# Kernel optimization log

Hardware: AMD Instinct MI355X
Metric: run time of the kernel (lower is better)

Reference implementation:

```python
"""Two layers of a chunk-causal hybrid streaming-encoder trunk.

Each layer: h = RMSNorm_pre(x); one combined input projection of h feeds three parallel
token mixers (A: chunked gMLP spatial gating, B: multi-head latent attention with a
decoupled rotary key, C: RG-LRU recurrence after a width-4 causal depthwise conv), each
multiplied by its own SiLU gate path, projected to D_MODEL, merged by per-channel sigmoid
gates (also columns of the combined projection), passed through one output projection,
RMSNorm_post, and added to the residual.

Input  x: (BATCH, SEQ, D_MODEL) float32.  Output: (BATCH, SEQ, D_MODEL).
All per-layer parameters are stacked along a leading DEPTH axis.
"""
import math
import jax, jax.numpy as jnp
from jax import lax
import numpy as np


D_MODEL = 1024
BATCH = 8
SEQ = 2048
DEPTH = 2

CHUNK = 64
EPS = 1e-6

GM_WIDTH = 1024
GM_GROUPS = 4
GM_BLOCK = 128

MLA_HEADS = 8
MLA_NOPE = 128
MLA_ROPE = 64
MLA_VDIM = 128
MLA_QK_DIM = MLA_NOPE + MLA_ROPE
MLA_Q_RANK = 384
MLA_KV_RANK = 256
MLA_WIDTH = MLA_HEADS * MLA_VDIM
ROPE_THETA = 10000.0
Q_BLOCK = 128

LRU_WIDTH = 1280
LRU_BLOCKS = 16
LRU_BW = LRU_WIDTH // LRU_BLOCKS
LRU_C = 8.0
CONV_W = 4

IN_SIZES = (GM_WIDTH, GM_WIDTH, GM_WIDTH, MLA_Q_RANK, MLA_KV_RANK, MLA_ROPE, MLA_WIDTH,
            LRU_WIDTH, LRU_WIDTH, D_MODEL, D_MODEL, D_MODEL)
N_IN = sum(IN_SIZES)


def _split_points():
    return [int(s) for s in np.cumsum(IN_SIZES)[:-1]]


def rmsnorm(x, g):
    xf = x.astype(jnp.float32)
    y = xf * lax.rsqrt(jnp.mean(xf * xf, axis=-1, keepdims=True) + EPS)
    return (y * g.astype(jnp.float32)).astype(x.dtype)


def layernorm(x, g, b):
    xf = x.astype(jnp.float32)
    mu = jnp.mean(xf, axis=-1, keepdims=True)
    var = jnp.mean(jnp.square(xf - mu), axis=-1, keepdims=True)
    y = (xf - mu) * lax.rsqrt(var + EPS)
    return (y * g.astype(jnp.float32) + b.astype(jnp.float32)).astype(x.dtype)


def rope(t, cos, sin):
    half = t.shape[-1] // 2
    t1, t2 = t[..., :half], t[..., half:]
    return jnp.concatenate([t1 * cos - t2 * sin, t2 * cos + t1 * sin], axis=-1)


def gmlp_spatial(u, v, ln_g, ln_b, ws, bs):
    B, S, _ = v.shape
    v = layernorm(v, ln_g, ln_b)
    vb = v.reshape(B, S // GM_BLOCK, GM_BLOCK, GM_GROUPS, GM_WIDTH // GM_GROUPS)
    idx = jnp.arange(GM_BLOCK)
    mask = (idx[None, :] // CHUNK) <= (idx[:, None] // CHUNK)
    ws_m = jnp.where(mask[None], ws, jnp.zeros_like(ws))
    sv = jnp.einsum('gij,bnjgc->bnigc', ws_m, vb) + bs.T[None, None, :, :, None]
    return u * sv.reshape(B, S, GM_WIDTH)


def mla_attention(c_q, c_kv, k_rope_in, q_norm_g, w_uq, kv_norm_g, w_ukv):
    B, S, _ = c_q.shape
    H = MLA_HEADS
    q = (rmsnorm(c_q, q_norm_g) @ w_uq).reshape(B, S, H, MLA_QK_DIM)
    kv = (rmsnorm(c_kv, kv_norm_g) @ w_ukv).reshape(B, S, H, MLA_NOPE + MLA_VDIM)
    q_nope, q_rope = q[..., :MLA_NOPE], q[..., MLA_NOPE:]
    k_nope, v = kv[..., :MLA_NOPE], kv[..., MLA_NOPE:]

    pos = jnp.arange(S, dtype=jnp.float32)
    inv_freq = ROPE_THETA ** (-jnp.arange(0, MLA_ROPE, 2, dtype=jnp.float32) / MLA_ROPE)
    ang = pos[:, None] * inv_freq[None, :]
    cos = jnp.cos(ang).astype(q.dtype)
    sin = jnp.sin(ang).astype(q.dtype)
    q_rope = rope(q_rope, cos[None, :, None, :], sin[None, :, None, :])
    k_rope = rope(k_rope_in, cos[None], sin[None])

    q = jnp.concatenate([q_nope, q_rope], axis=-1)
    k = jnp.concatenate([k_nope, jnp.broadcast_to(k_rope[:, :, None, :], (B, S, H, MLA_ROPE))], axis=-1)
    scale = 1.0 / math.sqrt(MLA_QK_DIM)
    nb = S // Q_BLOCK
    qb = q.reshape(B, nb, Q_BLOCK, H, MLA_QK_DIM).transpose(1, 0, 2, 3, 4)
    key_chunk = jnp.arange(S) // CHUNK

    def one_block(args):
        qi, bi = args
        s = jnp.einsum('bqhd,bkhd->bhqk', qi, k).astype(jnp.float32) * scale
        q_chunk = (bi * Q_BLOCK + jnp.arange(Q_BLOCK)) // CHUNK
        mask = key_chunk[None, :] <= q_chunk[:, None]
        s = jnp.where(mask[None, None], s, -1e30)
        p = jax.nn.softmax(s, axis=-1).astype(v.dtype)
        return jnp.einsum('bhqk,bkhd->bqhd', p, v)

    o = lax.map(one_block, (qb, jnp.arange(nb)))
    return o.transpose(1, 0, 2, 3, 4).reshape(B, S, MLA_WIDTH)


def rg_lru(x_c, conv_w, conv_b, w_a, b_a, w_x, b_x, lam):
    B, S, C = x_c.shape
    xc = lax.conv_general_dilated(
        x_c, conv_w[:, None, :].astype(x_c.dtype), window_strides=(1,), padding=[(CONV_W - 1, 0)],
        dimension_numbers=('NWC', 'WIO', 'NWC'), feature_group_count=C) + conv_b
    xb = xc.reshape(B, S, LRU_BLOCKS, LRU_BW)
    r = jax.nn.sigmoid(jnp.einsum('bshi,hij->bshj', xb, w_a).reshape(B, S, C) + b_a)
    i = jax.nn.sigmoid(jnp.einsum('bshi,hij->bshj', xb, w_x).reshape(B, S, C) + b_x)
    rf = r.astype(jnp.float32)
    log_a = -LRU_C * rf * jax.nn.softplus(-lam.astype(jnp.float32))
    a = jnp.exp(log_a)
    mult = jnp.sqrt(jnp.maximum(1.0 - jnp.exp(2.0 * log_a), 0.0))
    bterm = mult * (i.astype(jnp.float32) * xc.astype(jnp.float32))

    def combine(e1, e2):
        a1, b1 = e1
        a2, b2 = e2
        return a1 * a2, a2 * b1 + b2

    _, h = lax.associative_scan(combine, (a, bterm), axis=1)
    return h.astype(x_c.dtype)


def setup_inputs(seed: int = 0) -> dict:
    key = jax.random.key(seed)
    ks = iter(jax.random.split(key, 32))
    L, D = DEPTH, D_MODEL

    def nrm(shape, scale):
        return jax.random.normal(next(ks), shape, jnp.float32) * scale

    def gain(shape):
        return 1.0 + nrm(shape, 0.02)

    a_init = jax.random.uniform(next(ks), (L, LRU_WIDTH), jnp.float32, 0.9, 0.999)
    s = a_init ** (1.0 / LRU_C)
    lam = jnp.log(s) - jnp.log1p(-s)

    return {
        "x": nrm((BATCH, SEQ, D), 1.0),
        "pre_norm_g": gain((L, D)),
        "w_in": nrm((L, D, N_IN), D ** -0.5),
        "gm_ln_g": gain((L, GM_WIDTH)),
        "gm_ln_b": nrm((L, GM_WIDTH), 0.02),
        "gm_ws": nrm((L, GM_GROUPS, GM_BLOCK, GM_BLOCK), GM_BLOCK ** -0.5),
        "gm_bs": 1.0 + nrm((L, GM_GROUPS, GM_BLOCK), 0.02),
        "mla_q_norm_g": gain((L, MLA_Q_RANK)),
        "mla_w_uq": nrm((L, MLA_Q_RANK, MLA_HEADS * MLA_QK_DIM), MLA_Q_RANK ** -0.5),
        "mla_kv_norm_g": gain((L, MLA_KV_RANK)),
        "mla_w_ukv": nrm((L, MLA_KV_RANK, MLA_HEADS * (MLA_NOPE + MLA_VDIM)), MLA_KV_RANK ** -0.5),
        "lru_conv_w": nrm((L, CONV_W, LRU_WIDTH), CONV_W ** -0.5),
        "lru_conv_b": nrm((L, LRU_WIDTH), 0.01),
        "lru_w_a": nrm((L, LRU_BLOCKS, LRU_BW, LRU_BW), LRU_BW ** -0.5),
        "lru_b_a": nrm((L, LRU_WIDTH), 0.01),
        "lru_w_x": nrm((L, LRU_BLOCKS, LRU_BW, LRU_BW), LRU_BW ** -0.5),
        "lru_b_x": nrm((L, LRU_WIDTH), 0.01),
        "lru_lambda": lam,
        "w_proj_a": nrm((L, GM_WIDTH, D), GM_WIDTH ** -0.5),
        "w_proj_b": nrm((L, MLA_WIDTH, D), MLA_WIDTH ** -0.5),
        "w_proj_c": nrm((L, LRU_WIDTH, D), LRU_WIDTH ** -0.5),
        "w_out": nrm((L, D, D), D ** -0.5),
        "post_norm_g": gain((L, D)),
    }


def reference(x, pre_norm_g, w_in, gm_ln_g, gm_ln_b, gm_ws, gm_bs, mla_q_norm_g, mla_w_uq,
              mla_kv_norm_g, mla_w_ukv, lru_conv_w, lru_conv_b, lru_w_a, lru_b_a, lru_w_x,
              lru_b_x, lru_lambda, w_proj_a, w_proj_b, w_proj_c, w_out, post_norm_g):
    cuts = _split_points()
    for l in range(DEPTH):
        h = rmsnorm(x, pre_norm_g[l])
        proj = h @ w_in[l]
        (u, v, z_a, c_q, c_kv, k_rope, z_b, x_c, z_c,
         g_a, g_b, g_c) = jnp.split(proj, cuts, axis=-1)

        y_a = gmlp_spatial(u, v, gm_ln_g[l], gm_ln_b[l], gm_ws[l], gm_bs[l]) * jax.nn.silu(z_a)
        y_b = mla_attention(c_q, c_kv, k_rope, mla_q_norm_g[l], mla_w_uq[l],
                            mla_kv_norm_g[l], mla_w_ukv[l]) * jax.nn.silu(z_b)
        y_c = rg_lru(x_c, lru_conv_w[l], lru_conv_b[l], lru_w_a[l], lru_b_a[l],
                     lru_w_x[l], lru_b_x[l], lru_lambda[l]) * jax.nn.silu(z_c)

        merged = (jax.nn.sigmoid(g_a) * (y_a @ w_proj_a[l])
                  + jax.nn.sigmoid(g_b) * (y_b @ w_proj_b[l])
                  + jax.nn.sigmoid(g_c) * (y_c @ w_proj_c[l]))
        x = x + rmsnorm(merged @ w_out[l], post_norm_g[l])
    return x
```

## Files before the change

kernel.hip:

```cpp
#define MK_PROBE 0
#include <hip/hip_runtime.h>
#include <cstdio>
#include <cstdint>

#define LAS __attribute__((address_space(3)))
#define GAS __attribute__((address_space(1)))
typedef unsigned short bf16_t;
typedef short bf16x8 __attribute__((ext_vector_type(8)));
typedef short s16x4 __attribute__((ext_vector_type(4)));
typedef float f32x2 __attribute__((ext_vector_type(2)));
typedef float f32x4 __attribute__((ext_vector_type(4)));
typedef float f32x16 __attribute__((ext_vector_type(16)));
typedef unsigned u32x2 __attribute__((ext_vector_type(2)));
typedef unsigned u32x4 __attribute__((ext_vector_type(4)));
typedef __bf16 bf16x2_t __attribute__((ext_vector_type(2)));

__device__ __forceinline__ unsigned pk_bf16(float lo, float hi) { f32x2 v = {lo, hi}; bf16x2_t b = __builtin_convertvector(v, bf16x2_t); return __builtin_bit_cast(unsigned, b); }
__device__ __forceinline__ float bf_lo(unsigned w) { return __uint_as_float(w << 16); }
__device__ __forceinline__ float bf_hi(unsigned w) { return __uint_as_float(w & 0xffff0000u); }
__device__ __forceinline__ float bf1(bf16_t h) { return __uint_as_float(((unsigned)h) << 16); }
__device__ __forceinline__ bf16_t f2bf(float f) { return (bf16_t)(pk_bf16(f, 0.f) & 0xffffu); }
__device__ __forceinline__ float fsigmoid(float x) { return __builtin_amdgcn_rcpf(1.f + __expf(-x)); }
__device__ __forceinline__ float fsilu(float x) { return x * __builtin_amdgcn_rcpf(1.f + __expf(-x)); }
template <int XM> __device__ __forceinline__ float sx(float v) { return __int_as_float(__builtin_amdgcn_ds_swizzle(__float_as_int(v), (XM << 10) | 0x1f)); }
__device__ __forceinline__ float xsum32(float v) { auto rr = __builtin_amdgcn_permlane32_swap(__float_as_uint(v), __float_as_uint(v), false, false); return __uint_as_float(rr[0]) + __uint_as_float(rr[1]); }
__device__ __forceinline__ float wave_sum(float v) { v += sx<1>(v); v += sx<2>(v); v += sx<4>(v); v += sx<8>(v); v += sx<16>(v); return xsum32(v); }
#define LDS_WAIT() asm volatile("s_waitcnt lgkmcnt(0)" ::: "memory")
#define VM_WAIT() asm volatile("s_waitcnt vmcnt(0)" ::: "memory")

namespace g8 {
constexpr int BM = 256, BK = 64, HALF = 128, HTB = HALF * BK * 2, STAGE_BYTES = 8 * HTB, NXCD = 8, WGM = 8;
__host__ __device__ __forceinline__ int lds_byte(int r, int c) { const int st = (r >> 4) * 2 + (c >> 5), rr = r & 15, cc = c & 31, ob = rr * 64 + cc * 2; return st * 1024 + (ob ^ (((ob >> 9) & 1) << 5)); }
__host__ __device__ __forceinline__ void stage_rc(int b, int& R, int& C) { const int st = b / 1024, sb = b % 1024, swz = sb ^ (((sb >> 9) & 1) << 5); R = (st >> 1) * 16 + swz / 64; C = (st & 1) * 32 + (swz % 64) / 2; }
__host__ __device__ __forceinline__ int perm32(int rho) { const int n = rho >> 4, i = rho & 15; return 8 * (i >> 2) + 4 * n + (i & 3); }

struct UnitD { const char* A; const char* B; int nt, pm, pn, kind; };
constexpr int KEEP_ACC = 0x100;

struct TileOrder {
    int nM, nN, nwg, G, c;
    __device__ void init(int nM_, int nN_, int G_, int c_) { nM = nM_; nN = nN_; nwg = nM * nN; G = G_; c = c_; }
    __device__ bool tile(int i, int& pm, int& pn) const {
        const long L = (long)i * G + c; if (L >= nwg) return false;
        int wgid = (int)L; { const int q = nwg / NXCD, r = nwg % NXCD, xcd = wgid % NXCD, off = wgid / NXCD; wgid = (xcd < r ? xcd * (q + 1) : r * (q + 1) + (xcd - r) * q) + off; }
        const int nig = WGM * nN, gid = wgid / nig, fm = gid * WGM, gsz = (nM - fm) < WGM ? (nM - fm) : WGM;
        pm = fm + ((wgid % nig) % gsz); pn = (wgid % nig) / gsz; return true;
// ... 240 lines not shown
    unsigned char* wb = ws + WS_WB;
    constexpr int I1 = 16 * (4352 / 32), I2 = 16 * (6144 / 32), IQ = 6 * (1536 / 32), IKV = 4 * (2048 / 32), IPA = 16 * 32, IPB = 16 * 32, IPC = 20 * 32, IO = 16 * 32;
    constexpr int NITEMS = I1 + I2 + IQ + IKV + IPA + IPB + IPC + IO;
    const float* w_in = a.in[I_W_IN] + (size_t)l * 1024 * N_IN;
    for (int it = gw; it < NITEMS; it += NGW) {
        int r = it;
        if (r < I1) { tr_item(w_in, N_IN, 16, (bf16_t*)(wb + WB_W1T), 1024, MapW1(), nullptr, scr, r, lane); continue; } r -= I1;
        if (r < I2) { tr_item(w_in, N_IN, 16, (bf16_t*)(wb + WB_W2T), 1024, MapW2(), nullptr, scr, r, lane); continue; } r -= I2;
        if (r < IQ) { tr_item(a.in[I_W_UQ] + (size_t)l * 384 * 1536, 1536, 6, (bf16_t*)(wb + WB_WQT), 384, MapQ(), a.in[I_QN_G] + l * 384, scr, r, lane); continue; } r -= IQ;
        if (r < IKV) { tr_item(a.in[I_W_UKV] + (size_t)l * 256 * 2048, 2048, 4, (bf16_t*)(wb + WB_WKVT), 384, MapId(), a.in[I_KVN_G] + l * 256, scr, r, lane); continue; } r -= IKV;
        if (r < IPA) { tr_item(a.in[I_W_PA] + (size_t)l * 1024 * 1024, 1024, 16, (bf16_t*)(wb + WB_WPT), 3328, MapId(), nullptr, scr, r, lane); continue; } r -= IPA;
        if (r < IPB) { tr_item(a.in[I_W_PB] + (size_t)l * 1024 * 1024, 1024, 16, (bf16_t*)(wb + WB_WPT) + 1024, 3328, MapId(), nullptr, scr, r, lane); continue; } r -= IPB;
        if (r < IPC) { tr_item(a.in[I_W_PC] + (size_t)l * 1280 * 1024, 1024, 20, (bf16_t*)(wb + WB_WPT) + 2048, 3328, MapId(), nullptr, scr, r, lane); continue; } r -= IPC;
        tr_item(a.in[I_W_OUT] + (size_t)l * 1024 * 1024, 1024, 16, (bf16_t*)(wb + WB_WOT), 1024, MapId(), nullptr, scr, r, lane);
    }
    const int gt = (F.vcu * NWAVES + F.wave) * 64 + lane, NGT = F.G * NWAVES * 64;
    bf16_t* lwa = (bf16_t*)(ws + WS_LW); bf16_t* lwx = lwa + 16 * 80 * 96;
    const float* w_a = a.in[I_W_A] + (size_t)l * 16 * 80 * 80; const float* w_x = a.in[I_W_X] + (size_t)l * 16 * 80 * 80;
    for (int i = gt; i < 16 * 80 * 96; i += NGT) { const int k = i % 96, j = (i / 96) % 80, blk = i / (96 * 80);
        const float va = (k < 80) ? w_a[((size_t)blk * 80 + k) * 80 + j] : 0.f, vx = (k < 80) ? w_x[((size_t)blk * 80 + k) * 80 + j] : 0.f;
        lwa[i] = f2bf(va); lwx[i] = f2bf(vx); }
    { float* lct = (float*)(ws + WS_LCT); const float* cw = a.in[I_CONV_W] + (size_t)l * 4 * 1280;
      for (int c = gt; c < 1280; c += NGT) { f32x4 v0 = {cw[c], cw[1280 + c], cw[2560 + c], cw[3840 + c]};
          f32x4 v1 = {a.in[I_CONV_B][l * 1280 + c], a.in[I_B_A][l * 1280 + c], a.in[I_B_X][l * 1280 + c], -8.f * softplus_neg(a.in[I_LAM][l * 1280 + c])};
          *(f32x4*)(lct + c * 8) = v0; *(f32x4*)(lct + c * 8 + 4) = v1; } }
    bf16_t* gmw = (bf16_t*)(ws + WS_GMW); const float* gws = a.in[I_GM_WS] + (size_t)l * 4 * 128 * 128;
    for (int i = gt; i < 4 * 128 * 128; i += NGT) { const int j = i & 127, ii = (i >> 7) & 127; gmw[i] = f2bf(((j >> 6) <= (ii >> 6)) ? gws[i] : 0.f); }
}
__device__ __forceinline__ void rope_table(const Frame& F, unsigned char* ws) {
    const int gt = (F.vcu * NWAVES + F.wave) * 64 + lane_id(), NGT = F.G * NWAVES * 64;
    float* cs = (float*)(ws + WS_ROPE); float* sn = cs + 2048 * 32;
    for (int i = gt; i < 2048 * 32; i += NGT) { const int s = i >> 5, fi = i & 31; const float inv_freq = powf(10000.f, -(float)(2 * fi) / 64.f); const float ang = (float)s * inv_freq;
        cs[i] = cosf(ang); sn[i] = sinf(ang); }
}
__device__ __forceinline__ void norm_rows(const Frame& F, const bool nostore, const float* xin, const bf16_t* o, const float* g_post, float* xout, const float* g_pre, bf16_t* h) {
    const int gw = F.vcu * NWAVES + F.wave, NGW = F.G * NWAVES; const int lane = lane_id();
    f32x4 v[4], ov[4], nv[4]; u32x2 nov[4];
    if (gw < T) {
#pragma unroll
        for (int j = 0; j < 4; ++j) { nv[j] = *((const f32x4*)(xin + (size_t)gw * DM) + lane + 64 * j); nov[j] = o ? *((const u32x2*)(o + (size_t)gw * DM) + lane + 64 * j) : (u32x2){0u, 0u}; }
    }
    for (int m = gw; m < T; m += NGW) {
#pragma unroll
        for (int j = 0; j < 4; ++j) { v[j] = nv[j]; ov[j] = (f32x4){bf_lo(nov[j].x), bf_hi(nov[j].x), bf_lo(nov[j].y), bf_hi(nov[j].y)}; }
        const int mn = m + NGW;
        if (mn < T) {
#pragma unroll
// ... 9 lines not shown
            for (int j = 0; j < 4; ++j) { const f32x4 gp = *((const f32x4*)g_post + lane + 64 * j); v[j] = v[j] + ov[j] * r * gp; if (!nostore) xo[64 * j] = v[j]; }
        }
        if (g_pre) {
            float s = 0.f;
#pragma unroll
            for (int j = 0; j < 4; ++j) s += (v[j].x * v[j].x + v[j].y * v[j].y) + (v[j].z * v[j].z + v[j].w * v[j].w);
            const float r = rsqrtf(wave_sum(s) * (1.f / DM) + EPS);
            u32x2* ho = (u32x2*)(h + (size_t)m * DM) + lane;
#pragma unroll
            for (int j = 0; j < 4; ++j) { const f32x4 gp = *((const f32x4*)g_pre + lane + 64 * j); const f32x4 y = v[j] * r * gp; u32x2 w; w.x = pk_bf16(y.x, y.y); w.y = pk_bf16(y.z, y.w); if (!nostore) ho[64 * j] = w; }
        }
    }
}
using g8::UnitD;
constexpr float QSCALE = 0.07216878364870322f * 1.4426950408889634f;

struct SchedA {
    g8::TileOrder ord; const char* A; const char* B;
    __device__ __forceinline__ bool next(int i, UnitD& u) const { int pm, pn; if (!ord.tile(i, pm, pn)) return false;
        u.A = A + (size_t)pm * 256 * 2048; u.B = B + (size_t)pn * 256 * 2048; u.nt = 16; u.pm = pm; u.pn = pn; u.kind = 0; return true; }
};
struct EpiA {
    bf16_t* misc; bf16_t* xc; bf16_t* y; float* slab; bf16_t* kr; const float* cs; const float* sn;
    __device__ __forceinline__ void operator()(f32x4 (&acc)[2][2][4][2], const UnitD& u, int wr, int wc, int fr, int fq) const {
        const int pn = u.pn, rowp = wr * 64 + fr, lc = wc * 32 + 8 * fq;
        bf16_t* dst; int ld; bool act;
        if (pn < 3) { dst = misc + 256 * pn; ld = 768; act = false; }
        else if (pn < 8) { dst = xc + 256 * (pn - 3); ld = 1280; act = false; }
        else if (pn < 13) { dst = y + 2048 + 256 * (pn - 8); ld = YLD; act = true; }
        else { dst = y + 1024 + 256 * (pn - 13); ld = YLD; act = true; }
#pragma unroll
        for (int ai = 0; ai < 2; ++ai)
#pragma unroll
            for (int m = 0; m < 4; ++m) { const int rp = rowp + ai * 128 + m * 16; bf16_t* p = dst + ((size_t)u.pm * 256 + rp) * ld + lc;
#pragma unroll
                for (int bj = 0; bj < 2; ++bj) { f32x4 v0 = acc[ai][bj][m][0], v1 = acc[ai][bj][m][1];
                    if (pn == 2 && bj == 1) { if (wc < 2) { const int g = 4 * wc + fq; const size_t r = (size_t)u.pm * 256 + rp; const int pos = (int)(r & 2047);
                            const f32x4 c4 = *(const f32x4*)(cs + pos * 32 + 4 * g), s4 = *(const f32x4*)(sn + pos * 32 + 4 * g);
                            const f32x4 o1 = v0 * c4 - v1 * s4, o2 = v1 * c4 + v0 * s4; bf16_t* kp = kr + r * 64 + 4 * g;
                            u32x2 w1, w2; w1.x = pk_bf16(o1.x, o1.y); w1.y = pk_bf16(o1.z, o1.w); w2.x = pk_bf16(o2.x, o2.y); w2.y = pk_bf16(o2.z, o2.w);
                            *(u32x2*)kp = w1; *(u32x2*)(kp + 32) = w2; }
                        continue; }
                    if (pn < 3) { float ss = (v0.x * v0.x + v0.y * v0.y) + (v0.z * v0.z + v0.w * v0.w) + (v1.x * v1.x + v1.y * v1.y) + (v1.z * v1.z + v1.w * v1.w);
                        ss += sx<16>(ss); ss = xsum32(ss);
                        if (fq == 0) slab[(((size_t)u.pm * 6 + pn * 2 + bj) * 4 + wc) * 256 + rp] = ss; }
                    if (act) { v0.x = fsilu(v0.x); v0.y = fsilu(v0.y); v0.z = fsilu(v0.z); v0.w = fsilu(v0.w); v1.x = fsilu(v1.x); v1.y = fsilu(v1.y); v1.z = fsilu(v1.z); v1.w = fsilu(v1.w); }
                    u32x4 w; w.x = pk_bf16(v0.x, v0.y); w.y = pk_bf16(v0.z, v0.w); w.z = pk_bf16(v1.x, v1.y); w.w = pk_bf16(v1.z, v1.w);
                    *(u32x4*)(p + bj * 128) = w; } }
    }
};

struct SchedZ {
    int v; const char* A; const char* B;
    __device__ __forceinline__ bool next(int i, UnitD& u) const { if (i > 0 || (v & 3) != 0 || v >= 256) return false; const int pm = v >> 2;
        u.A = A + (size_t)pm * 256 * 2048; u.B = B + (size_t)16 * 256 * 2048; u.nt = 16; u.pm = pm; u.pn = 16; u.kind = 0; return true; }
};
struct SchedQKV {
    int v; const char* misc; const char* wq; const char* wkv;
    __device__ __forceinline__ bool next(int i, UnitD& u) const { if (v >= 256) return false; const int role = v & 3, pm = v >> 2; int pn;
        if (role == 0) { if (i > 0) return false; pn = 0; }
        else if (role == 1) { if (i > 4) return false; pn = (i == 0) ? 1 : 5 + i; }
        else { if (i > 3) return false; pn = (i < 2) ? (2 * role - 2 + i) : (10 + 2 * (role - 2) + (i - 2)); }
        u.pm = pm; u.pn = pn; u.kind = 0;
        if (pn < 6) { u.A = misc + (size_t)pm * 256 * 1536; u.B = wq + (size_t)pn * 256 * 768; u.nt = 6; }
        else { u.A = misc + (size_t)pm * 256 * 1536 + 384 * 2; u.B = wkv + (size_t)(pn - 6) * 256 * 768; u.nt = 4; }
        return true; }
};
struct EpiQKV {
    bf16_t* q; bf16_t* y; bf16_t* vv; const float* slab; const float* cs; const float* sn;
    __device__ __forceinline__ void operator()(f32x4 (&acc)[2][2][4][2], const UnitD& u, int wr, int wc, int fr, int fq) const {
        const int pn = u.pn, rowp = wr * 64 + fr, lc = wc * 32 + 8 * fq; const bool isq = pn < 6;
// ... 12 lines not shown
                s += sx<16>(s); s = xsum32(s);
                float rs = rsqrtf(s * (isq ? (1.f / 384.f) : (1.f / 256.f)) + EPS); if (isq) rs *= QSCALE;
#pragma unroll
                for (int bj = 0; bj < 2; ++bj) { f32x4 v0 = acc[ai][bj][m][0] * rs, v1 = acc[ai][bj][m][1] * rs;
                    if (pn < 4) { const int j0 = 256 * pn + 128 * bj + lc; bf16_t* p = q + r * 1536 + (j0 >> 7) * 192 + (j0 & 127);
                        u32x4 w; w.x = pk_bf16(v0.x, v0.y); w.y = pk_bf16(v0.z, v0.w); w.z = pk_bf16(v1.x, v1.y); w.w = pk_bf16(v1.z, v1.w); *(u32x4*)p = w; }
                    else if (pn < 6) { const int jj = 256 * (pn - 4) + 128 * bj + lc, hh = jj >> 6, g = (jj & 63) >> 3; const int pos = (int)(r & 2047);
                        const f32x4 c4 = *(const f32x4*)(cs + pos * 32 + 4 * g), s4 = *(const f32x4*)(sn + pos * 32 + 4 * g);
                        const f32x4 o1 = v0 * c4 - v1 * s4, o2 = v1 * c4 + v0 * s4; bf16_t* p = q + r * 1536 + hh * 192 + 128 + 4 * g;
                        u32x2 w1, w2; w1.x = pk_bf16(o1.x, o1.y); w1.y = pk_bf16(o1.z, o1.w); w2.x = pk_bf16(o2.x, o2.y); w2.y = pk_bf16(o2.z, o2.w);
                        *(u32x2*)p = w1; *(u32x2*)(p + 32) = w2; }
                    else { const int hd = pn - 6; bf16_t* p = (bj == 0) ? (y + r * YLD + hd * 128 + lc) : (vv + r * 1024 + hd * 128 + lc);
                        u32x4 w; w.x = pk_bf16(v0.x, v0.y); w.y = pk_bf16(v0.z, v0.w); w.z = pk_bf16(v1.x, v1.y); w.w = pk_bf16(v1.z, v1.w); *(u32x4*)p = w; } } }
    }
};

struct SchedD {
    g8::TileOrder ord; const char* A; const char* B;
    __device__ __forceinline__ bool next(int i, UnitD& u) const { int pm, pn; if (!ord.tile(i, pm, pn)) return false;
        u.A = A + (size_t)pm * 256 * 2048; u.B = B + (size_t)pn * 256 * 2048; u.nt = 16; u.pm = pm; u.pn = pn; u.kind = 0; return true; }
};
struct EpiD {
    bf16_t* y; bf16_t* v1; bf16_t* g; float* vslab;
    __device__ __forceinline__ void operator()(f32x4 (&acc)[2][2][4][2], const UnitD& u, int wr, int wc, int fr, int fq) const {
        const int pn = u.pn, rowp = wr * 64 + fr, lc = wc * 32 + 8 * fq;
#pragma unroll
        for (int ai = 0; ai < 2; ++ai)
#pragma unroll
            for (int m = 0; m < 4; ++m) { const size_t r = (size_t)u.pm * 256 + rowp + ai * 128 + m * 16;
                if (pn < 8) { const f32x4 u0 = acc[ai][0][m][0], u1 = acc[ai][0][m][1], z0 = acc[ai][1][m][0], z1 = acc[ai][1][m][1];
                    u32x4 w; w.x = pk_bf16(u0.x * fsilu(z0.x), u0.y * fsilu(z0.y)); w.y = pk_bf16(u0.z * fsilu(z0.z), u0.w * fsilu(z0.w));
                    w.z = pk_bf16(u1.x * fsilu(z1.x), u1.y * fsilu(z1.y)); w.w = pk_bf16(u1.z * fsilu(z1.z), u1.w * fsilu(z1.w));
                    *(u32x4*)(y + r * YLD + 128 * pn + lc) = w; }
                else {
#pragma unroll
                    for (int bj = 0; bj < 2; ++bj) { f32x4 v0 = acc[ai][bj][m][0], v1_ = acc[ai][bj][m][1]; bf16_t* p;
                        if (pn < 12) { p = v1 + r * 1024 + 256 * (pn - 8) + 128 * bj + lc;
                            float s1 = (v0.x + v0.y) + (v0.z + v0.w) + (v1_.x + v1_.y) + (v1_.z + v1_.w);
                            float s2 = (v0.x * v0.x + v0.y * v0.y) + (v0.z * v0.z + v0.w * v0.w) + (v1_.x * v1_.x + v1_.y * v1_.y) + (v1_.z * v1_.z + v1_.w * v1_.w);
                            s1 += sx<16>(s1); s1 = xsum32(s1); s2 += sx<16>(s2); s2 = xsum32(s2);
                            if (fq == 0) *(f32x2*)(vslab + r * 64 + (((pn - 8) * 2 + bj) * 4 + wc) * 2) = (f32x2){s1, s2}; }
                        else { p = g + r * 3072 + 256 * (pn - 12) + 128 * bj + lc;
                            v0.x = fsigmoid(v0.x); v0.y = fsigmoid(v0.y); v0.z = fsigmoid(v0.z); v0.w = fsigmoid(v0.w); v1_.x = fsigmoid(v1_.x); v1_.y = fsigmoid(v1_.y); v1_.z = fsigmoid(v1_.z); v1_.w = fsigmoid(v1_.w); }
                        u32x4 w; w.x = pk_bf16(v0.x, v0.y); w.y = pk_bf16(v0.z, v0.w); w.z = pk_bf16(v1_.x, v1_.y); w.w = pk_bf16(v1_.z, v1_.w); *(u32x4*)p = w; } } }
    }
};

struct SchedF {
    g8::TileOrder ord; const char* A; const char* B;
    __device__ __forceinline__ bool next(int i, UnitD& u) const { if (i >= 3) return false; int pm, pn; if (!ord.tile(0, pm, pn)) return false;
        const size_t ko = (i == 0) ? 0 : (i == 1 ? 1024 * 2 : 2048 * 2);
        u.A = A + (size_t)pm * 256 * (YLD * 2) + ko; u.B = B + (size_t)pn * 256 * (YLD * 2) + ko; u.nt = (i == 2) ? 20 : 16; u.pm = pm; u.pn = pn; u.kind = (i < 2) ? (i | g8::KEEP_ACC) : i; return true; }
};
struct EpiF {
    const bf16_t* g; bf16_t* merged;
    __device__ __forceinline__ void operator()(f32x4 (&acc)[2][2][4][2], const UnitD& u, int wr, int wc, int fr, int fq) const {
        const int seg = u.kind & 3, rowp = wr * 64 + fr, lc = wc * 32 + 8 * fq;
#pragma unroll
        for (int ai = 0; ai < 2; ++ai)
#pragma unroll
            for (int m = 0; m < 4; ++m) { const size_t r = (size_t)u.pm * 256 + rowp + ai * 128 + m * 16;
#pragma unroll
                for (int bj = 0; bj < 2; ++bj) { const int col = 256 * u.pn + 128 * bj + lc; const bf16_t* gp = g + r * 3072 + seg * 1024 + col;
                    const u32x4 a = *(const u32x4*)gp; f32x4 f0, f1;
                    f0.x = bf_lo(a.x); f0.y = bf_hi(a.x); f0.z = bf_lo(a.y); f0.w = bf_hi(a.y); f1.x = bf_lo(a.z); f1.y = bf_hi(a.z); f1.z = bf_lo(a.w); f1.w = bf_hi(a.w);
                    if (seg < 2) { const u32x4 b = *(const u32x4*)(gp + 1024);
                        f0.x *= __builtin_amdgcn_rcpf(bf_lo(b.x)); f0.y *= __builtin_amdgcn_rcpf(bf_hi(b.x)); f0.z *= __builtin_amdgcn_rcpf(bf_lo(b.y)); f0.w *= __builtin_amdgcn_rcpf(bf_hi(b.y));
// ... 123 lines not shown
#pragma unroll
            for (int ks = 0; ks < 3; ++ks) af[rt][ks] = *(const LAS bf16x8*)(xt + (16 * rt + cl + 3) * 208 + (32 * ks + 8 * kg) * 2);
        bf16x8 wA[2][3], wX[2][3];
#pragma unroll
        for (int ks = 0; ks < 3; ++ks) { const size_t wo = ((size_t)blk * 80 + cl) * 96 + 32 * ks + 8 * kg; wA[0][ks] = *(const bf16x8*)(lwa + wo); wX[0][ks] = *(const bf16x8*)(lwx + wo); }
#pragma unroll
        for (int ct = 0; ct < 5; ++ct) { const int c = blk * 80 + 16 * ct + cl; const int cur = ct & 1;
            if (ct + 1 < 5) {
#pragma unroll
                for (int ks = 0; ks < 3; ++ks) { const size_t wo = ((size_t)blk * 80 + 16 * (ct + 1) + cl) * 96 + 32 * ks + 8 * kg; wA[cur ^ 1][ks] = *(const bf16x8*)(lwa + wo); wX[cur ^ 1][ks] = *(const bf16x8*)(lwx + wo); } }
            const f32x4 c1 = *(const f32x4*)(lct + c * 8 + 4); const float ba_c = c1.y, bx_c = c1.z, sp8 = c1.w;
            f32x4 ra[4], rx[4];
#pragma unroll
            for (int rt = 0; rt < 4; ++rt) { ra[rt] = (f32x4){0.f, 0.f, 0.f, 0.f}; rx[rt] = (f32x4){0.f, 0.f, 0.f, 0.f}; }
#pragma unroll
            for (int ks = 0; ks < 3; ++ks)
#pragma unroll
                for (int rt = 0; rt < 4; ++rt) { ra[rt] = __builtin_amdgcn_mfma_f32_16x16x32_bf16(af[rt][ks], wA[cur][ks], ra[rt], 0, 0, 0); rx[rt] = __builtin_amdgcn_mfma_f32_16x16x32_bf16(af[rt][ks], wX[cur][ks], rx[rt], 0, 0, 0); }
            float hin = (PASS == 2) ? hin_l[c] : 0.f; float totA = 1.f, totB = 0.f;
#pragma unroll
            for (int rt = 0; rt < 4; ++rt) { float av[4], bv[4];
#pragma unroll
                for (int e = 0; e < 4; ++e) { const float r = fsigmoid(ra[rt][e] + ba_c), ig = fsigmoid(rx[rt][e] + bx_c);
                    const float aa = __expf(sp8 * r); const float mult = sqrtf(fmaxf(1.f - aa * aa, 0.f));
                    const float xcv = bf1(*(const LAS bf16_t*)(xt + (16 * rt + 4 * kg + e + 3) * 208 + (16 * ct + cl) * 2));
                    av[e] = aa; bv[e] = mult * ig * xcv; }
                float sA = av[0], sB = bv[0];
#pragma unroll
                for (int e = 1; e < 4; ++e) { sB = av[e] * sB + bv[e]; sA *= av[e]; }
                float iA = sA, iB = sB;
                { const float pA = __shfl(iA, lane - 16), pB = __shfl(iB, lane - 16); if (kg >= 1) { iB = iA * pB + iB; iA = iA * pA; } }
                { const float pA = __shfl(iA, lane - 32), pB = __shfl(iB, lane - 32); if (kg >= 2) { iB = iA * pB + iB; iA = iA * pA; } }
                const float tA = __shfl(iA, 48 + cl), tB = __shfl(iB, 48 + cl);
                if (PASS == 1) { totB = tA * totB + tB; totA *= tA; }
                else {
                    float eA = __shfl(iA, lane - 16), eB = __shfl(iB, lane - 16); if (kg == 0) { eA = 1.f; eB = 0.f; }
                    float h = eA * hin + eB;
#pragma unroll
                    for (int e = 0; e < 4; ++e) { h = av[e] * h + bv[e]; *(LAS bf16_t*)(xt + (16 * rt + 4 * kg + e + 3) * 208 + (16 * ct + cl) * 2) = f2bf(h); }
                    hin = tA * hin + tB;
                }
            }
            if (PASS == 1) { if (kg == 0) *(f32x2v*)(agg + (((size_t)b * 32 + k) * 1280 + c) * 2) = (f32x2v){totA, totB}; }
        }
        LDS_WAIT(); asm volatile("" ::: "memory");
        if (PASS == 2) {
            int ln = lane; asm volatile("" : "+v"(ln));
// ... 58 lines not shown
            for (int ks = 0; ks < 3; ++ks) af[rt][ks] = *(const LAS bf16x8*)(xt + (16 * rt + cl + 3) * 208 + (32 * ks + 8 * kg) * 2);
        bf16x8 wA[3], wX[3];
#pragma unroll
        for (int ks = 0; ks < 3; ++ks) { const size_t wo = ((size_t)blk * 80 + cl) * 96 + 32 * ks + 8 * kg; wA[ks] = *(const bf16x8*)(lwa + wo); wX[ks] = *(const bf16x8*)(lwx + wo); }
        unsigned pk[5][4][2];
#pragma unroll
        for (int ct = 0; ct < 5; ++ct) { const int c = blk * 80 + 16 * ct + cl;
            const f32x4 c1 = *(const f32x4*)(lct + c * 8 + 4); const float ba_c = c1.y, bx_c = c1.z, sp8 = c1.w;
            f32x4 ra[4], rx[4];
#pragma unroll
            for (int rt = 0; rt < 4; ++rt) { ra[rt] = (f32x4){0.f, 0.f, 0.f, 0.f}; rx[rt] = (f32x4){0.f, 0.f, 0.f, 0.f}; }
#pragma unroll
            for (int ks = 0; ks < 3; ++ks)
#pragma unroll
                for (int rt = 0; rt < 4; ++rt) { ra[rt] = __builtin_amdgcn_mfma_f32_16x16x32_bf16(af[rt][ks], wA[ks], ra[rt], 0, 0, 0); rx[rt] = __builtin_amdgcn_mfma_f32_16x16x32_bf16(af[rt][ks], wX[ks], rx[rt], 0, 0, 0); }
            if (ct + 1 < 5) {
#pragma unroll
                for (int ks = 0; ks < 3; ++ks) { const size_t wo = ((size_t)blk * 80 + 16 * (ct + 1) + cl) * 96 + 32 * ks + 8 * kg; wA[ks] = *(const bf16x8*)(lwa + wo); wX[ks] = *(const bf16x8*)(lwx + wo); } }
            float av[4][4], bv[4][4], iA[4], iB[4];
#pragma unroll
            for (int rt = 0; rt < 4; ++rt) {
#pragma unroll
                for (int e = 0; e < 4; ++e) { const float r = fsigmoid(ra[rt][e] + ba_c), ig = fsigmoid(rx[rt][e] + bx_c);
                    const float aa = __expf(sp8 * r); const float mult = sqrtf(fmaxf(1.f - aa * aa, 0.f));
                    const float xcv = bf1(*(const LAS bf16_t*)(xt + (16 * rt + 4 * kg + e + 3) * 208 + (16 * ct + cl) * 2));
                    av[rt][e] = aa; bv[rt][e] = mult * ig * xcv; }
                float sA = av[rt][0], sB = bv[rt][0];
#pragma unroll
                for (int e = 1; e < 4; ++e) { sB = av[rt][e] * sB + bv[rt][e]; sA *= av[rt][e]; }
                iA[rt] = sA; iB[rt] = sB; }
            { float pA[4], pB[4];
#pragma unroll
              for (int rt = 0; rt < 4; ++rt) { pA[rt] = __shfl(iA[rt], lane - 16); pB[rt] = __shfl(iB[rt], lane - 16); }
#pragma unroll
              for (int rt = 0; rt < 4; ++rt) if (kg >= 1) { iB[rt] = iA[rt] * pB[rt] + iB[rt]; iA[rt] = iA[rt] * pA[rt]; }
#pragma unroll
              for (int rt = 0; rt < 4; ++rt) { pA[rt] = __shfl(iA[rt], lane - 32); pB[rt] = __shfl(iB[rt], lane - 32); }
#pragma unroll
              for (int rt = 0; rt < 4; ++rt) if (kg >= 2) { iB[rt] = iA[rt] * pB[rt] + iB[rt]; iA[rt] = iA[rt] * pA[rt]; } }
            float tA[4], tB[4], eA[4], eB[4];
#pragma unroll
            for (int rt = 0; rt < 4; ++rt) { tA[rt] = __shfl(iA[rt], 48 + cl); tB[rt] = __shfl(iB[rt], 48 + cl); eA[rt] = __shfl(iA[rt], lane - 16); eB[rt] = __shfl(iB[rt], lane - 16); }
            float hl = 0.f, pl = 1.f;
#pragma unroll
            for (int rt = 0; rt < 4; ++rt) { if (kg == 0) { eA[rt] = 1.f; eB[rt] = 0.f; }
                float h = eA[rt] * hl + eB[rt], pp = eA[rt] * pl, P[4];
#pragma unroll
                for (int e = 0; e < 4; ++e) { h = av[rt][e] * h + bv[rt][e]; pp *= av[rt][e]; P[e] = pp;
                    *(LAS bf16_t*)(xt + (16 * rt + 4 * kg + e + 3) * 208 + (16 * ct + cl) * 2) = f2bf(h); }
                pk[ct][rt][0] = pk_bf16(P[0], P[1]); pk[ct][rt][1] = pk_bf16(P[2], P[3]);
                hl = tA[rt] * hl + tB[rt]; pl *= tA[rt];
            }
            if (kg == 0) __hip_atomic_store(agg64 + ((size_t)b * 32 + k) * 1280 + c, ((unsigned long long)__float_as_uint(hl) << 32) | (unsigned long long)__float_as_uint(pl), __ATOMIC_RELAXED, __HIP_MEMORY_SCOPE_AGENT);
        }
        asm volatile("s_waitcnt vmcnt(0)" ::: "memory");
        if (lane == 0) __hip_atomic_store(flags + k * 16 + blk, epoch, __ATOMIC_RELAXED, __HIP_MEMORY_SCOPE_AGENT);
        if (k > 0) {
            for (unsigned spins = 0; spins < (1u << 20); ++spins) {
                const unsigned f = (lane < k) ? __hip_atomic_load(flags + lane * 16 + blk, __ATOMIC_RELAXED, __HIP_MEMORY_SCOPE_AGENT) : epoch;
                if (__all(f == epoch)) break;
                __builtin_amdgcn_s_sleep(2);
            }
            float fa[5], fb[5];
#pragma unroll
            for (int ct = 0; ct < 5; ++ct) { fa[ct] = 1.f; fb[ct] = 0.f; }
            const int j0 = (k * kg) >> 2, j1 = (k * (kg + 1)) >> 2;
            const unsigned long long* ag0 = agg64 + (size_t)b * 32 * 1280 + blk * 80 + cl;
#pragma unroll 2
            for (int j = j0; j < j1; ++j) {
                unsigned long long w[5];
#pragma unroll
                for (int ct = 0; ct < 5; ++ct) w[ct] = __hip_atomic_load(ag0 + (size_t)j * 1280 + 16 * ct, __ATOMIC_RELAXED, __HIP_MEMORY_SCOPE_AGENT);
#pragma unroll
                for (int ct = 0; ct < 5; ++ct) { const float A = __uint_as_float((unsigned)w[ct]), B = __uint_as_float((unsigned)(w[ct] >> 32)); fb[ct] = A * fb[ct] + B; fa[ct] *= A; } }
#pragma unroll
            for (int ct = 0; ct < 5; ++ct) { float iA = fa[ct], iB = fb[ct];
                { const float pA = __shfl(iA, lane - 16), pB = __shfl(iB, lane - 16); if (kg >= 1) { iB = iA * pB + iB; iA = iA * pA; } }
                { const float pA = __shfl(iA, lane - 32), pB = __shfl(iB, lane - 32); if (kg >= 2) { iB = iA * pB + iB; iA = iA * pA; } }
                const float cin = __shfl(iB, 48 + cl);
#pragma unroll
                for (int rt = 0; rt < 4; ++rt) { const float P[4] = {bf_lo(pk[ct][rt][0]), bf_hi(pk[ct][rt][0]), bf_lo(pk[ct][rt][1]), bf_hi(pk[ct][rt][1])};
#pragma unroll
                    for (int e = 0; e < 4; ++e) { LAS bf16_t* hp = (LAS bf16_t*)(xt + (16 * rt + 4 * kg + e + 3) * 208 + (16 * ct + cl) * 2); *hp = f2bf(bf1(*hp) + P[e] * cin); } } }
        }
        LDS_WAIT(); asm volatile("" ::: "memory");
        {
            int ln = lane; asm volatile("" : "+v"(ln));
            bf16_t* ybase = y + r0 * YLD + 2048 + blk * 80; u32x4 zc[10];
#pragma unroll
            for (int i = 0; i < 10; ++i) { const int idx = ln + 64 * i; const int row = idx / 10, ch = idx - row * 10; zc[i] = *(const u32x4*)(ybase + (unsigned)(row * YLD + ch * 8)); }
#pragma unroll
            for (int i = 0; i < 10; ++i) { const int idx = ln + 64 * i; const int row = idx / 10, ch = idx - row * 10; const u32x4 hv = *(const LAS u32x4*)(xt + (row + 3) * 208 + ch * 16); u32x4 o;
                o.x = pk_bf16(bf_lo(hv.x) * bf_lo(zc[i].x), bf_hi(hv.x) * bf_hi(zc[i].x)); o.y = pk_bf16(bf_lo(hv.y) * bf_lo(zc[i].y), bf_hi(hv.y) * bf_hi(zc[i].y));
                o.z = pk_bf16(bf_lo(hv.z) * bf_lo(zc[i].z), bf_hi(hv.z) * bf_hi(zc[i].z)); o.w = pk_bf16(bf_lo(hv.w) * bf_lo(zc[i].w), bf_hi(hv.w) * bf_hi(zc[i].w));
                if (!nostore) *(u32x4*)(ybase + (unsigned)(row * YLD + ch * 8)) = o; }
            LDS_WAIT(); asm volatile("" ::: "memory");
        }
// ... 249 lines not shown
    extern __shared__ __attribute__((aligned(16))) unsigned char lds_raw[];
    Frame F;
    F.lds = (LAS unsigned char*)lds_raw;
    F.wave = __builtin_amdgcn_readfirstlane((int)threadIdx.x >> 6);
    F.G = gridDim.x; { const int bx = blockIdx.x; F.vcu = (F.G % 8 == 0) ? (bx % 8) * (F.G / 8) + bx / 8 : bx; }
    volatile LAS unsigned* MISCW = (volatile LAS unsigned*)(F.lds + MISC_OFF);
    for (int u = threadIdx.x; u < (LDS_BYTES - RING_BYTES) / 4; u += NWAVES * 64) ((LAS unsigned*)(F.lds + RING_BYTES))[u] = 0u;
    __syncthreads();
    unsigned* ctl = (unsigned*)(args.ws + WS_CTL);
#if MK_PER_PHASE
    const int lo = args.ph_lo, hi = args.ph_hi;
    const bool multi = (hi - lo) > 1;
#else
    constexpr int lo = 0, hi = N_PHASES;
    constexpr bool multi = true;
#endif
    XcdBarrier bar; bar.bar = ctl + CW_BAR; bar.x = 0; bar.st = nullptr;
    if (multi) bar = xcd_barrier_post(ctl + CW_BAR, MISCW + 8);
#define IN(k) (lo <= (k) && (k) < hi)
#define SEAM(k) do { if (IN((k) + 1)) xcd_barrier(bar); } while (0)
#define xcd_barrier_if(c, b) do { if (c) xcd_barrier(b); } while (0)

typedef const __attribute__((address_space(4))) Args* KArgP;
#define PHASE_PTRS \
    KArgP kp = (KArgP)__builtin_amdgcn_kernarg_segment_ptr(); asm volatile("" : "+s"(kp)); Args la; \
    _Pragma("unroll") for (int i_ = 0; i_ < N_INPUTS; ++i_) la.in[i_] = kp->in[i_]; la.out = kp->out; la.ws = kp->ws; la.ph_lo = 0; la.ph_hi = 0; \
    unsigned char* ws = la.ws; asm volatile("" : "+s"(ws)); Frame Fp = F; int bid = (int)blockIdx.x; asm volatile("" : "+s"(Fp.wave), "+s"(Fp.vcu), "+s"(Fp.G), "+s"(bid)); (void)bid; \
    bf16_t* Hb = (bf16_t*)(ws + WS_H); bf16_t* Yb = (bf16_t*)(ws + WS_Y); \
    bf16_t* MISCb = (bf16_t*)(ws + WS_MISC); bf16_t* XCb = (bf16_t*)(ws + WS_XC); bf16_t* Qb = (bf16_t*)(ws + WS_Q); bf16_t* VVb = (bf16_t*)(ws + WS_VV); bf16_t* KRb = (bf16_t*)(ws + WS_KR); \
    bf16_t* V1b = (bf16_t*)(ws + WS_V1); bf16_t* Gb = (bf16_t*)(ws + WS_G); bf16_t* Ob = (bf16_t*)(ws + WS_O); \
    float* SLAB = (float*)(ws + WS_SLAB); float* AGG = (float*)(ws + WS_AGG); const float* CS = (const float*)(ws + WS_ROPE); const float* SN = CS + 2048 * 32; \
    const unsigned char* wb = ws + WS_WB; (void)Hb; (void)Yb; (void)MISCb; (void)XCb; (void)Qb; (void)VVb; (void)KRb; (void)V1b; (void)Gb; (void)Ob; (void)SLAB; (void)AGG; (void)CS; (void)SN; (void)wb;
    if (IN(0)) {
        { PHASE_PTRS
        convert_weights(Fp, la, ws, 0);
        rope_table(Fp, ws);
        norm_rows(Fp, false, la.in[I_X], nullptr, nullptr, nullptr, la.in[I_PRE_G], Hb);
        }
        SEAM(0);
    }
#pragma nounroll
    for (int l = 0; l < DEPTH; ++l) {
        const int pb = 1 + 8 * l;
        if (IN(pb + 0)) {
            { const bool nostore = false; (void)nostore;
            PHASE_PTRS
            SchedA S; S.ord.init(64, 16, Fp.G, bid); S.A = (const char*)Hb; S.B = (const char*)(wb + WB_W1T);
            EpiA E{MISCb, XCb, Yb, SLAB, KRb, CS, SN};
            g8::gemm_stream(Fp.lds, Fp.wave * 64 + lane_id(), 2048u, 2048u, S, E);
            }
// ... 102 lines not shown
```

Baseline: 1.705 ms.

## Micro-optimize epilogues, exp2 transcendentals, aggregate loads, and global address-space hints

Replaces __expf-based sigmoid/SiLU and the RG-LRU decay exponent with raw exp2 (pre-scaling lambda by log2e) and uses the hardware sqrt builtin. Templates the GEMM epilogues on kind so per-element branches on pn are resolved at compile time. Batches up to eight aggregate atomic loads per lane before the scan to expose memory-level parallelism. Adds address-space assumptions on kernel pointers so flat accesses can lower to global instructions. These trim ALU and issue overhead but add register pressure and code size, and the raw builtins give slightly different rounding.

```diff
diff --git a/kernel.hip b/kernel.hip
--- a/kernel.hip
+++ b/kernel.hip
@@ -20,8 +20,9 @@
 __device__ __forceinline__ float bf_hi(unsigned w) { return __uint_as_float(w & 0xffff0000u); }
 __device__ __forceinline__ float bf1(bf16_t h) { return __uint_as_float(((unsigned)h) << 16); }
 __device__ __forceinline__ bf16_t f2bf(float f) { return (bf16_t)(pk_bf16(f, 0.f) & 0xffffu); }
-__device__ __forceinline__ float fsigmoid(float x) { return __builtin_amdgcn_rcpf(1.f + __expf(-x)); }
-__device__ __forceinline__ float fsilu(float x) { return x * __builtin_amdgcn_rcpf(1.f + __expf(-x)); }
+__device__ __forceinline__ float fexp2(float x) { return __builtin_amdgcn_exp2f(x); }
+__device__ __forceinline__ float fsigmoid(float x) { return __builtin_amdgcn_rcpf(1.f + fexp2(x * -1.4426950408889634f)); }
+__device__ __forceinline__ float fsilu(float x) { return x * __builtin_amdgcn_rcpf(1.f + fexp2(x * -1.4426950408889634f)); }
 template <int XM> __device__ __forceinline__ float sx(float v) { return __int_as_float(__builtin_amdgcn_ds_swizzle(__float_as_int(v), (XM << 10) | 0x1f)); }
 __device__ __forceinline__ float xsum32(float v) { auto rr = __builtin_amdgcn_permlane32_swap(__float_as_uint(v), __float_as_uint(v), false, false); return __uint_as_float(rr[0]) + __uint_as_float(rr[1]); }
 __device__ __forceinline__ float wave_sum(float v) { v += sx<1>(v); v += sx<2>(v); v += sx<4>(v); v += sx<8>(v); v += sx<16>(v); return xsum32(v); }
@@ -308,7 +309,7 @@
         lwa[i] = f2bf(va); lwx[i] = f2bf(vx); }
     { float* lct = (float*)(ws + WS_LCT); const float* cw = a.in[I_CONV_W] + (size_t)l * 4 * 1280;
       for (int c = gt; c < 1280; c += NGT) { f32x4 v0 = {cw[c], cw[1280 + c], cw[2560 + c], cw[3840 + c]};
-          f32x4 v1 = {a.in[I_CONV_B][l * 1280 + c], a.in[I_B_A][l * 1280 + c], a.in[I_B_X][l * 1280 + c], -8.f * softplus_neg(a.in[I_LAM][l * 1280 + c])};
+          f32x4 v1 = {a.in[I_CONV_B][l * 1280 + c], a.in[I_B_A][l * 1280 + c], a.in[I_B_X][l * 1280 + c], -8.f * 1.4426950408889634f * softplus_neg(a.in[I_LAM][l * 1280 + c])};
           *(f32x4*)(lct + c * 8) = v0; *(f32x4*)(lct + c * 8 + 4) = v1; } }
     bf16_t* gmw = (bf16_t*)(ws + WS_GMW); const float* gws = a.in[I_GM_WS] + (size_t)l * 4 * 128 * 128;
     for (int i = gt; i < 4 * 128 * 128; i += NGT) { const int j = i & 127, ii = (i >> 7) & 127; gmw[i] = f2bf(((j >> 6) <= (ii >> 6)) ? gws[i] : 0.f); }
@@ -364,31 +365,35 @@
 };
 struct EpiA {
     bf16_t* misc; bf16_t* xc; bf16_t* y; float* slab; bf16_t* kr; const float* cs; const float* sn;
-    __device__ __forceinline__ void operator()(f32x4 (&acc)[2][2][4][2], const UnitD& u, int wr, int wc, int fr, int fq) const {
+    template <int KIND>
+    __device__ __forceinline__ void body(f32x4 (&acc)[2][2][4][2], const UnitD& u, bf16_t* dst, int ld, int wr, int wc, int fr, int fq) const {
         const int pn = u.pn, rowp = wr * 64 + fr, lc = wc * 32 + 8 * fq;
-        bf16_t* dst; int ld; bool act;
-        if (pn < 3) { dst = misc + 256 * pn; ld = 768; act = false; }
-        else if (pn < 8) { dst = xc + 256 * (pn - 3); ld = 1280; act = false; }
-        else if (pn < 13) { dst = y + 2048 + 256 * (pn - 8); ld = YLD; act = true; }
-        else { dst = y + 1024 + 256 * (pn - 13); ld = YLD; act = true; }
 #pragma unroll
         for (int ai = 0; ai < 2; ++ai)
 #pragma unroll
             for (int m = 0; m < 4; ++m) { const int rp = rowp + ai * 128 + m * 16; bf16_t* p = dst + ((size_t)u.pm * 256 + rp) * ld + lc;
 #pragma unroll
                 for (int bj = 0; bj < 2; ++bj) { f32x4 v0 = acc[ai][bj][m][0], v1 = acc[ai][bj][m][1];
-                    if (pn == 2 && bj == 1) { if (wc < 2) { const int g = 4 * wc + fq; const size_t r = (size_t)u.pm * 256 + rp; const int pos = (int)(r & 2047);
-                            const f32x4 c4 = *(const f32x4*)(cs + pos * 32 + 4 * g), s4 = *(const f32x4*)(sn + pos * 32 + 4 * g);
-                            const f32x4 o1 = v0 * c4 - v1 * s4, o2 = v1 * c4 + v0 * s4; bf16_t* kp = kr + r * 64 + 4 * g;
-                            u32x2 w1, w2; w1.x = pk_bf16(o1.x, o1.y); w1.y = pk_bf16(o1.z, o1.w); w2.x = pk_bf16(o2.x, o2.y); w2.y = pk_bf16(o2.z, o2.w);
-                            *(u32x2*)kp = w1; *(u32x2*)(kp + 32) = w2; }
-                        continue; }
-                    if (pn < 3) { float ss = (v0.x * v0.x + v0.y * v0.y) + (v0.z * v0.z + v0.w * v0.w) + (v1.x * v1.x + v1.y * v1.y) + (v1.z * v1.z + v1.w * v1.w);
+                    if (KIND == 0) {
+                        if (pn == 2 && bj == 1) { if (wc < 2) { const int g = 4 * wc + fq; const size_t r = (size_t)u.pm * 256 + rp; const int pos = (int)(r & 2047);
+                                const f32x4 c4 = *(const f32x4*)(cs + pos * 32 + 4 * g), s4 = *(const f32x4*)(sn + pos * 32 + 4 * g);
+                                const f32x4 o1 = v0 * c4 - v1 * s4, o2 = v1 * c4 + v0 * s4; bf16_t* kp = kr + r * 64 + 4 * g;
+                                u32x2 w1, w2; w1.x = pk_bf16(o1.x, o1.y); w1.y = pk_bf16(o1.z, o1.w); w2.x = pk_bf16(o2.x, o2.y); w2.y = pk_bf16(o2.z, o2.w);
+                                *(u32x2*)kp = w1; *(u32x2*)(kp + 32) = w2; }
+                            continue; }
+                        float ss = (v0.x * v0.x + v0.y * v0.y) + (v0.z * v0.z + v0.w * v0.w) + (v1.x * v1.x + v1.y * v1.y) + (v1.z * v1.z + v1.w * v1.w);
                         ss += sx<16>(ss); ss = xsum32(ss);
                         if (fq == 0) slab[(((size_t)u.pm * 6 + pn * 2 + bj) * 4 + wc) * 256 + rp] = ss; }
-                    if (act) { v0.x = fsilu(v0.x); v0.y = fsilu(v0.y); v0.z = fsilu(v0.z); v0.w = fsilu(v0.w); v1.x = fsilu(v1.x); v1.y = fsilu(v1.y); v1.z = fsilu(v1.z); v1.w = fsilu(v1.w); }
+                    if (KIND == 2) { v0.x = fsilu(v0.x); v0.y = fsilu(v0.y); v0.z = fsilu(v0.z); v0.w = fsilu(v0.w); v1.x = fsilu(v1.x); v1.y = fsilu(v1.y); v1.z = fsilu(v1.z); v1.w = fsilu(v1.w); }
                     u32x4 w; w.x = pk_bf16(v0.x, v0.y); w.y = pk_bf16(v0.z, v0.w); w.z = pk_bf16(v1.x, v1.y); w.w = pk_bf16(v1.z, v1.w);
                     *(u32x4*)(p + bj * 128) = w; } }
+    }
+    __device__ __forceinline__ void operator()(f32x4 (&acc)[2][2][4][2], const UnitD& u, int wr, int wc, int fr, int fq) const {
+        const int pn = u.pn;
+        if (pn < 3) body<0>(acc, u, misc + 256 * pn, 768, wr, wc, fr, fq);
+        else if (pn < 8) body<1>(acc, u, xc + 256 * (pn - 3), 1280, wr, wc, fr, fq);
+        else if (pn < 13) body<2>(acc, u, y + 2048 + 256 * (pn - 8), YLD, wr, wc, fr, fq);
+        else body<2>(acc, u, y + 1024 + 256 * (pn - 13), YLD, wr, wc, fr, fq);
     }
 };
 
@@ -447,20 +452,21 @@
 };
 struct EpiD {
     bf16_t* y; bf16_t* v1; bf16_t* g; float* vslab;
-    __device__ __forceinline__ void operator()(f32x4 (&acc)[2][2][4][2], const UnitD& u, int wr, int wc, int fr, int fq) const {
+    template <int KIND>
+    __device__ __forceinline__ void body(f32x4 (&acc)[2][2][4][2], const UnitD& u, int wr, int wc, int fr, int fq) const {
         const int pn = u.pn, rowp = wr * 64 + fr, lc = wc * 32 + 8 * fq;
 #pragma unroll
         for (int ai = 0; ai < 2; ++ai)
 #pragma unroll
             for (int m = 0; m < 4; ++m) { const size_t r = (size_t)u.pm * 256 + rowp + ai * 128 + m * 16;
-                if (pn < 8) { const f32x4 u0 = acc[ai][0][m][0], u1 = acc[ai][0][m][1], z0 = acc[ai][1][m][0], z1 = acc[ai][1][m][1];
+                if (KIND == 0) { const f32x4 u0 = acc[ai][0][m][0], u1 = acc[ai][0][m][1], z0 = acc[ai][1][m][0], z1 = acc[ai][1][m][1];
                     u32x4 w; w.x = pk_bf16(u0.x * fsilu(z0.x), u0.y * fsilu(z0.y)); w.y = pk_bf16(u0.z * fsilu(z0.z), u0.w * fsilu(z0.w));
                     w.z = pk_bf16(u1.x * fsilu(z1.x), u1.y * fsilu(z1.y)); w.w = pk_bf16(u1.z * fsilu(z1.z), u1.w * fsilu(z1.w));
                     *(u32x4*)(y + r * YLD + 128 * pn + lc) = w; }
                 else {
 #pragma unroll
                     for (int bj = 0; bj < 2; ++bj) { f32x4 v0 = acc[ai][bj][m][0], v1_ = acc[ai][bj][m][1]; bf16_t* p;
-                        if (pn < 12) { p = v1 + r * 1024 + 256 * (pn - 8) + 128 * bj + lc;
+                        if (KIND == 1) { p = v1 + r * 1024 + 256 * (pn - 8) + 128 * bj + lc;
                             float s1 = (v0.x + v0.y) + (v0.z + v0.w) + (v1_.x + v1_.y) + (v1_.z + v1_.w);
                             float s2 = (v0.x * v0.x + v0.y * v0.y) + (v0.z * v0.z + v0.w * v0.w) + (v1_.x * v1_.x + v1_.y * v1_.y) + (v1_.z * v1_.z + v1_.w * v1_.w);
                             s1 += sx<16>(s1); s1 = xsum32(s1); s2 += sx<16>(s2); s2 = xsum32(s2);
@@ -468,6 +474,9 @@
                         else { p = g + r * 3072 + 256 * (pn - 12) + 128 * bj + lc;
                             v0.x = fsigmoid(v0.x); v0.y = fsigmoid(v0.y); v0.z = fsigmoid(v0.z); v0.w = fsigmoid(v0.w); v1_.x = fsigmoid(v1_.x); v1_.y = fsigmoid(v1_.y); v1_.z = fsigmoid(v1_.z); v1_.w = fsigmoid(v1_.w); }
                         u32x4 w; w.x = pk_bf16(v0.x, v0.y); w.y = pk_bf16(v0.z, v0.w); w.z = pk_bf16(v1_.x, v1_.y); w.w = pk_bf16(v1_.z, v1_.w); *(u32x4*)p = w; } } }
+    }
+    __device__ __forceinline__ void operator()(f32x4 (&acc)[2][2][4][2], const UnitD& u, int wr, int wc, int fr, int fq) const {
+        if (u.pn < 8) body<0>(acc, u, wr, wc, fr, fq); else if (u.pn < 12) body<1>(acc, u, wr, wc, fr, fq); else body<2>(acc, u, wr, wc, fr, fq);
     }
 };
 
@@ -637,7 +646,7 @@
             for (int rt = 0; rt < 4; ++rt) { float av[4], bv[4];
 #pragma unroll
                 for (int e = 0; e < 4; ++e) { const float r = fsigmoid(ra[rt][e] + ba_c), ig = fsigmoid(rx[rt][e] + bx_c);
-                    const float aa = __expf(sp8 * r); const float mult = sqrtf(fmaxf(1.f - aa * aa, 0.f));
+                    const float aa = fexp2(sp8 * r); const float mult = __builtin_amdgcn_sqrtf(fmaxf(1.f - aa * aa, 0.f));
                     const float xcv = bf1(*(const LAS bf16_t*)(xt + (16 * rt + 4 * kg + e + 3) * 208 + (16 * ct + cl) * 2));
                     av[e] = aa; bv[e] = mult * ig * xcv; }
                 float sA = av[0], sB = bv[0];
@@ -742,7 +751,7 @@
             for (int rt = 0; rt < 4; ++rt) {
 #pragma unroll
                 for (int e = 0; e < 4; ++e) { const float r = fsigmoid(ra[rt][e] + ba_c), ig = fsigmoid(rx[rt][e] + bx_c);
-                    const float aa = __expf(sp8 * r); const float mult = sqrtf(fmaxf(1.f - aa * aa, 0.f));
+                    const float aa = fexp2(sp8 * r); const float mult = __builtin_amdgcn_sqrtf(fmaxf(1.f - aa * aa, 0.f));
                     const float xcv = bf1(*(const LAS bf16_t*)(xt + (16 * rt + 4 * kg + e + 3) * 208 + (16 * ct + cl) * 2));
                     av[rt][e] = aa; bv[rt][e] = mult * ig * xcv; }
                 float sA = av[rt][0], sB = bv[rt][0];
@@ -786,13 +795,16 @@
             for (int ct = 0; ct < 5; ++ct) { fa[ct] = 1.f; fb[ct] = 0.f; }
             const int j0 = (k * kg) >> 2, j1 = (k * (kg + 1)) >> 2;
             const unsigned long long* ag0 = agg64 + (size_t)b * 32 * 1280 + blk * 80 + cl;
-#pragma unroll 2
-            for (int j = j0; j < j1; ++j) {
-                unsigned long long w[5];
-#pragma unroll
-                for (int ct = 0; ct < 5; ++ct) w[ct] = __hip_atomic_load(ag0 + (size_t)j * 1280 + 16 * ct, __ATOMIC_RELAXED, __HIP_MEMORY_SCOPE_AGENT);
-#pragma unroll
-                for (int ct = 0; ct < 5; ++ct) { const float A = __uint_as_float((unsigned)w[ct]), B = __uint_as_float((unsigned)(w[ct] >> 32)); fb[ct] = A * fb[ct] + B; fa[ct] *= A; } }
+            {
+                unsigned long long w[8][5];
+#pragma unroll
+                for (int jj = 0; jj < 8; ++jj)
+#pragma unroll
+                    for (int ct = 0; ct < 5; ++ct) w[jj][ct] = (j0 + jj < j1) ? __hip_atomic_load(ag0 + (size_t)(j0 + jj) * 1280 + 16 * ct, __ATOMIC_RELAXED, __HIP_MEMORY_SCOPE_AGENT) : 0x000000003f800000ull;
+#pragma unroll
+                for (int jj = 0; jj < 8; ++jj)
+#pragma unroll
+                    for (int ct = 0; ct < 5; ++ct) { const float A = __uint_as_float((unsigned)w[jj][ct]), B = __uint_as_float((unsigned)(w[jj][ct] >> 32)); fb[ct] = A * fb[ct] + B; fa[ct] *= A; } }
 #pragma unroll
             for (int ct = 0; ct < 5; ++ct) { float iA = fa[ct], iB = fb[ct];
                 { const float pA = __shfl(iA, lane - 16), pB = __shfl(iB, lane - 16); if (kg >= 1) { iB = iA * pB + iB; iA = iA * pA; } }
@@ -1088,10 +1100,15 @@
 #define xcd_barrier_if(c, b) do { if (c) xcd_barrier(b); } while (0)
 
 typedef const __attribute__((address_space(4))) Args* KArgP;
+#if defined(__HIP_DEVICE_COMPILE__)
+#define AS_GLOBAL(p) __builtin_assume(!__builtin_amdgcn_is_shared((const __attribute__((address_space(0))) void*)(p)) && !__builtin_amdgcn_is_private((const __attribute__((address_space(0))) void*)(p)))
+#else
+#define AS_GLOBAL(p) ((void)0)
+#endif
 #define PHASE_PTRS \
     KArgP kp = (KArgP)__builtin_amdgcn_kernarg_segment_ptr(); asm volatile("" : "+s"(kp)); Args la; \
-    _Pragma("unroll") for (int i_ = 0; i_ < N_INPUTS; ++i_) la.in[i_] = kp->in[i_]; la.out = kp->out; la.ws = kp->ws; la.ph_lo = 0; la.ph_hi = 0; \
-    unsigned char* ws = la.ws; asm volatile("" : "+s"(ws)); Frame Fp = F; int bid = (int)blockIdx.x; asm volatile("" : "+s"(Fp.wave), "+s"(Fp.vcu), "+s"(Fp.G), "+s"(bid)); (void)bid; \
+    _Pragma("unroll") for (int i_ = 0; i_ < N_INPUTS; ++i_) { la.in[i_] = kp->in[i_]; AS_GLOBAL(la.in[i_]); } la.out = kp->out; AS_GLOBAL(la.out); la.ph_lo = 0; la.ph_hi = 0; \
+    unsigned char* ws = kp->ws; AS_GLOBAL(ws); la.ws = ws; Frame Fp = F; int bid = (int)blockIdx.x; asm volatile("" : "+s"(Fp.wave), "+s"(Fp.vcu), "+s"(Fp.G), "+s"(bid)); (void)bid; \
     bf16_t* Hb = (bf16_t*)(ws + WS_H); bf16_t* Yb = (bf16_t*)(ws + WS_Y); \
     bf16_t* MISCb = (bf16_t*)(ws + WS_MISC); bf16_t* XCb = (bf16_t*)(ws + WS_XC); bf16_t* Qb = (bf16_t*)(ws + WS_Q); bf16_t* VVb = (bf16_t*)(ws + WS_VV); bf16_t* KRb = (bf16_t*)(ws + WS_KR); \
     bf16_t* V1b = (bf16_t*)(ws + WS_V1); bf16_t* Gb = (bf16_t*)(ws + WS_G); bf16_t* Ob = (bf16_t*)(ws + WS_O); \
```

New measurement: 1.686 ms. About the same (-1.1%).
